# Performance work log

Measured on AMD Instinct MI355X. Metric: run time of the kernel, lower is better.

## Reference

```python
import numpy as np
import jax, jax.numpy as jnp
from jax import lax

D_MODEL = 1024
BATCH = 8
SEQ = 2048
DEPTH = 2

GRID_W = 64
CTX_LEN = 256
N_MIXERS = 2
N_HEADS = 16
HEAD_DIM = D_MODEL // N_HEADS
NA_KH = 8
NA_KW = 16
NA_QCB = NA_KW
NA_KCB = 2 * NA_KW
WA_KV_HEADS = 4
WA_GROUPS = N_HEADS // WA_KV_HEADS
WA_WINDOW = 128
WA_BLOCK = 128
D_FF = 2816
FFN_RES = 0.5
ROPE_BASE = 10000.0
N_MOD = 9
ALPHA = (2 * DEPTH) ** 0.25
BETA = (8 * DEPTH) ** -0.25
LN_EPS = 1e-5
NEG_INF = -1e30
N_NA_LAYERS = (DEPTH + 1) // 2
N_WA_LAYERS = DEPTH // 2


def layer_norm(x, g, b):
    xf = x.astype(jnp.float32)
    mu = jnp.mean(xf, axis=-1, keepdims=True)
    var = jnp.mean(jnp.square(xf - mu), axis=-1, keepdims=True)
    return ((xf - mu) * lax.rsqrt(var + LN_EPS)).astype(x.dtype) * g + b


def modulate(h, shift, scale):
    return h * (1.0 + scale) + shift


def swiglu(u, w_in, w_out):
    a, v = jnp.split(u @ w_in, 2, axis=-1)
    return (jax.nn.silu(a) * v) @ w_out


def ffn_sublayer(h, shift, scale, gate, w_in, w_out, g, b):
    y = swiglu(modulate(h, shift, scale), w_in, w_out)
    return layer_norm(ALPHA * h + FFN_RES * gate * y, g, b)


def axial_rope(x):
    S = x.shape[1]
    t = jnp.arange(S, dtype=jnp.int32)
    rows = (t // GRID_W).astype(jnp.float32)
    cols = (t % GRID_W).astype(jnp.float32)
    n = HEAD_DIM // 4
    inv_freq = ROPE_BASE ** (-jnp.arange(n, dtype=jnp.float32) / n)
    half = HEAD_DIM // 2

    def rot(xa, pos):
        ang = pos[:, None] * inv_freq[None, :]
        cos = jnp.cos(ang)[None, :, None, :].astype(x.dtype)
        sin = jnp.sin(ang)[None, :, None, :].astype(x.dtype)
        x1, x2 = xa[..., :n], xa[..., n:]
        return jnp.concatenate([x1 * cos - x2 * sin, x2 * cos + x1 * sin], axis=-1)

    return jnp.concatenate([rot(x[..., :half], rows), rot(x[..., half:], cols)], axis=-1)


def ctx_attention(qc, kc, vc, sink):
    B, C, H, d = qc.shape
    hk = kc.shape[2]
    g = H // hk
    qg = qc.reshape(B, C, hk, g, d)
    s = jnp.einsum('bqhgd,bkhd->bhgqk', qg, kc).astype(jnp.float32)
    if sink is not None:
        sk = jnp.broadcast_to(sink.astype(jnp.float32).reshape(1, hk, g, 1, 1), s.shape[:-1] + (1,))
        s = jnp.concatenate([s, sk], axis=-1)
    p = jax.nn.softmax(s, axis=-1)[..., :C].astype(vc.dtype)
    o = jnp.einsum('bhgqk,bkhd->bqhgd', p, vc)
    return o.reshape(B, C, H * d)


def neighborhood_attention(u_lat, u_ctx, w_qkv, w_o, rpb, with_ctx_out):
    B, S, _ = u_lat.shape
    C = u_ctx.shape[1]
    rows = S // GRID_W
    kh = min(NA_KH, rows)
    scale = HEAD_DIM ** -0.5
    qkv = (u_lat @ w_qkv).reshape(B, rows, GRID_W, 3, N_HEADS, HEAD_DIM)
    q = qkv[:, :, :, 0] * scale
    k = qkv[:, :, :, 1]
    v = qkv[:, :, :, 2]
    kvc = (u_ctx @ w_qkv[:, D_MODEL:]).reshape(B, C, 2, N_HEADS, HEAD_DIM)
    kc, vc = kvc[:, :, 0], kvc[:, :, 1]

    ncb = GRID_W // NA_QCB
    qcol = np.arange(GRID_W).reshape(ncb, NA_QCB)
    blk_start = np.clip(np.arange(ncb) * NA_QCB - NA_KW // 2, 0, GRID_W - NA_KCB)
    kcol = blk_start[:, None] + np.arange(NA_KCB)[None, :]
    win_start = np.clip(qcol - NA_KW // 2, 0, GRID_W - NA_KW)
    col_valid = (kcol[:, None, :] >= win_start[..., None]) & (kcol[:, None, :] < win_start[..., None] + NA_KW)
    col_off = np.clip(kcol[:, None, :] - qcol[..., None], -(NA_KW - 1), NA_KW - 1) + NA_KW - 1
    bias_cols = jnp.where(col_valid, rpb[:, :, col_off].astype(jnp.float32), NEG_INF)
    n_win = kh * NA_KCB

    def row_block(r):
        rs = jnp.clip(r - kh // 2, 0, rows - kh)
        q_r = lax.dynamic_index_in_dim(q, r, axis=1, keepdims=False).reshape(B, ncb, NA_QCB, N_HEADS, HEAD_DIM)
        k_r = lax.dynamic_slice_in_dim(k, rs, kh, axis=1)[:, :, kcol]
        v_r = lax.dynamic_slice_in_dim(v, rs, kh, axis=1)[:, :, kcol]
        row_idx = rs + jnp.arange(kh) - r + NA_KH - 1
        bias = jnp.take(bias_cols, row_idx, axis=1).transpose(0, 2, 3, 1, 4)[None]
        s_win = jnp.einsum('bcqhd,bicjhd->bhcqij', q_r, k_r).astype(jnp.float32) + bias
        s_win = s_win.reshape(B, N_HEADS, ncb, NA_QCB, n_win)
        s_ctx = jnp.einsum('bcqhd,bkhd->bhcqk', q_r, kc).astype(jnp.float32)
        p = jax.nn.softmax(jnp.concatenate([s_win, s_ctx], axis=-1), axis=-1).astype(v.dtype)
        p_win = p[..., :n_win].reshape(B, N_HEADS, ncb, NA_QCB, kh, NA_KCB)
        p_ctx = p[..., n_win:]
        o = (jnp.einsum('bhcqij,bicjhd->bcqhd', p_win, v_r)
             + jnp.einsum('bhcqk,bkhd->bcqhd', p_ctx, vc))
        return o.reshape(B, GRID_W, D_MODEL)

    out = lax.map(row_block, jnp.arange(rows, dtype=jnp.int32))
    y_lat = out.transpose(1, 0, 2, 3).reshape(B, S, D_MODEL) @ w_o
    y_ctx = None
    if with_ctx_out:
        qc = (u_ctx @ w_qkv[:, :D_MODEL]).reshape(B, C, N_HEADS, HEAD_DIM) * scale
        y_ctx = ctx_attention(qc, kc, vc, None) @ w_o
    return y_lat, y_ctx


def window_gqa(u_lat, u_ctx, w_qkv, w_o, sinks, with_ctx_out):
    B, S, _ = u_lat.shape
    C = u_ctx.shape[1]
    dq = N_HEADS * HEAD_DIM
    dkv = WA_KV_HEADS * HEAD_DIM
    scale = HEAD_DIM ** -0.5
    qkv = u_lat @ w_qkv
    q = axial_rope(qkv[..., :dq].reshape(B, S, N_HEADS, HEAD_DIM)) * scale
    k = axial_rope(qkv[..., dq:dq + dkv].reshape(B, S, WA_KV_HEADS, HEAD_DIM))
    v = qkv[..., dq + dkv:].reshape(B, S, WA_KV_HEADS, HEAD_DIM)
    kvc = u_ctx @ w_qkv[:, dq:]
    kc = kvc[..., :dkv].reshape(B, C, WA_KV_HEADS, HEAD_DIM)
    vc = kvc[..., dkv:].reshape(B, C, WA_KV_HEADS, HEAD_DIM)

    nb = S // WA_BLOCK
    pad = ((0, 0), (WA_BLOCK, WA_BLOCK), (0, 0), (0, 0))
    k_pad = jnp.pad(k, pad)
    v_pad = jnp.pad(v, pad)
    q_blk = q.reshape(B, nb, WA_BLOCK, WA_KV_HEADS, WA_GROUPS, HEAD_DIM)
    sink = sinks.astype(jnp.float32).reshape(1, WA_KV_HEADS, WA_GROUPS, 1, 1)
    qi = jnp.arange(WA_BLOCK, dtype=jnp.int32)
    kj = jnp.arange(3 * WA_BLOCK, dtype=jnp.int32)
    n_win = 3 * WA_BLOCK

    def band_block(b):
        qb = lax.dynamic_index_in_dim(q_blk, b, axis=1, keepdims=False)
        kb = lax.dynamic_slice_in_dim(k_pad, b * WA_BLOCK, n_win, axis=1)
        vb = lax.dynamic_slice_in_dim(v_pad, b * WA_BLOCK, n_win, axis=1)
        pos_q = b * WA_BLOCK + qi
        pos_k = (b - 1) * WA_BLOCK + kj
        valid = ((jnp.abs(pos_q[:, None] - pos_k[None, :]) <= WA_WINDOW)
                 & (pos_k >= 0)[None, :] & (pos_k < S)[None, :])
        s_win = jnp.where(valid, jnp.einsum('bqhgd,bkhd->bhgqk', qb, kb).astype(jnp.float32), NEG_INF)
        s_ctx = jnp.einsum('bqhgd,bkhd->bhgqk', qb, kc).astype(jnp.float32)
        s_sink = jnp.broadcast_to(sink, s_win.shape[:-1] + (1,))
        p = jax.nn.softmax(jnp.concatenate([s_win, s_ctx, s_sink], axis=-1), axis=-1).astype(v.dtype)
        o = (jnp.einsum('bhgqk,bkhd->bqhgd', p[..., :n_win], vb)
             + jnp.einsum('bhgqk,bkhd->bqhgd', p[..., n_win:n_win + C], vc))
        return o.reshape(B, WA_BLOCK, D_MODEL)

    out = lax.map(band_block, jnp.arange(nb, dtype=jnp.int32))
    y_lat = out.transpose(1, 0, 2, 3).reshape(B, S, D_MODEL) @ w_o
    y_ctx = None
    if with_ctx_out:
        qc = (u_ctx @ w_qkv[:, :dq]).reshape(B, C, N_HEADS, HEAD_DIM) * scale
        y_ctx = ctx_attention(qc, kc, vc, sinks) @ w_o
    return y_lat, y_ctx


def setup_inputs(seed: int = 0) -> dict:
    key = jax.random.key(seed)
    ks = jax.random.split(key, 16)
    f32 = jnp.float32
    dq = N_HEADS * HEAD_DIM
    dkv = WA_KV_HEADS * HEAD_DIM

    def nrm(k, shape, s):
        return jax.random.normal(k, shape, f32) * s

    return {
        "x": nrm(ks[0], (BATCH, SEQ, D_MODEL), 1.0),
        "c": nrm(ks[1], (BATCH, D_MODEL), 1.0),
        "ctx": nrm(ks[2], (BATCH, CTX_LEN, D_MODEL), 1.0),
        "c_ctx": nrm(ks[3], (D_MODEL,), 1.0),
        "w_mod": nrm(ks[4], (DEPTH, D_MODEL, N_MOD * D_MODEL), 0.5 * D_MODEL ** -0.5),
        "b_mod": nrm(ks[5], (DEPTH, N_MOD * D_MODEL), 0.02),
        "ln_g": 1.0 + nrm(ks[6], (DEPTH, 3, D_MODEL), 0.02),
        "ln_b": nrm(ks[7], (DEPTH, 3, D_MODEL), 0.02),
        "ffn_w_in": nrm(ks[8], (DEPTH, 2, D_MODEL, 2 * D_FF), D_MODEL ** -0.5),
        "ffn_w_out": nrm(ks[9], (DEPTH, 2, D_FF, D_MODEL), BETA * D_FF ** -0.5),
        "na_w_qkv": nrm(ks[10], (N_NA_LAYERS, D_MODEL, 3 * dq), D_MODEL ** -0.5),
        "na_w_o": nrm(ks[11], (N_NA_LAYERS, dq, D_MODEL), BETA * dq ** -0.5),
        "na_rpb": nrm(ks[12], (N_NA_LAYERS, N_HEADS, 2 * NA_KH - 1, 2 * NA_KW - 1), 0.1),
        "wa_w_qkv": nrm(ks[13], (N_WA_LAYERS, D_MODEL, dq + 2 * dkv), D_MODEL ** -0.5),
        "wa_w_o": nrm(ks[14], (N_WA_LAYERS, dq, D_MODEL), BETA * dq ** -0.5),
        "wa_sinks": nrm(ks[15], (N_WA_LAYERS, N_HEADS), 0.5),
    }


def reference(x, c, ctx, c_ctx, w_mod, b_mod, ln_g, ln_b, ffn_w_in, ffn_w_out,
              na_w_qkv, na_w_o, na_rpb, wa_w_qkv, wa_w_o, wa_sinks):
    h_lat, h_ctx = x, ctx
    silu_c = jax.nn.silu(c)
    silu_cc = jax.nn.silu(c_ctx)
    for i in range(DEPTH):
        ctx_needed = i < DEPTH - 1
        m_lat = jnp.split((silu_c @ w_mod[i] + b_mod[i])[:, None, :], N_MOD, axis=-1)
        m_ctx = jnp.split((silu_cc @ w_mod[i] + b_mod[i])[None, None, :], N_MOD, axis=-1)

        h_lat = ffn_sublayer(h_lat, m_lat[0], m_lat[1], m_lat[2], ffn_w_in[i, 0], ffn_w_out[i, 0], ln_g[i, 0], ln_b[i, 0])
        h_ctx = ffn_sublayer(h_ctx, m_ctx[0], m_ctx[1], m_ctx[2], ffn_w_in[i, 0], ffn_w_out[i, 0], ln_g[i, 0], ln_b[i, 0])

        u_lat = modulate(h_lat, m_lat[3], m_lat[4])
        u_ctx = modulate(h_ctx, m_ctx[3], m_ctx[4])
        j = i // N_MIXERS
        if i % N_MIXERS == 0:
            y_lat, y_ctx = neighborhood_attention(u_lat, u_ctx, na_w_qkv[j], na_w_o[j], na_rpb[j], ctx_needed)
        else:
            y_lat, y_ctx = window_gqa(u_lat, u_ctx, wa_w_qkv[j], wa_w_o[j], wa_sinks[j], ctx_needed)
        h_lat = layer_norm(ALPHA * h_lat + m_lat[5] * y_lat, ln_g[i, 1], ln_b[i, 1])

        h_lat = ffn_sublayer(h_lat, m_lat[6], m_lat[7], m_lat[8], ffn_w_in[i, 1], ffn_w_out[i, 1], ln_g[i, 2], ln_b[i, 2])
        if ctx_needed:
            h_ctx = layer_norm(ALPHA * h_ctx + m_ctx[5] * y_ctx, ln_g[i, 1], ln_b[i, 1])
            h_ctx = ffn_sublayer(h_ctx, m_ctx[6], m_ctx[7], m_ctx[8], ffn_w_in[i, 1], ffn_w_out[i, 1], ln_g[i, 2], ln_b[i, 2])
    return h_lat
```

## Files before the change

### kernel.hip

```cpp
#include <hip/hip_runtime.h>
#include <hip/hip_cooperative_groups.h>
#include <cstdio>
#include <cstdint>
namespace cg = cooperative_groups;
namespace pg8 {
#define PG8_LAS __attribute__((address_space(3)))
typedef unsigned short bf16_t;
typedef short bf16x8 __attribute__((ext_vector_type(8)));
typedef float f32x4 __attribute__((ext_vector_type(4)));
typedef unsigned u32x4 __attribute__((ext_vector_type(4)));
constexpr int BM = 256, BK = 64, HALF = 128, HTB = HALF * BK * 2  , STAGE_BYTES = 8 * HTB, NXCD = 8, WGM = 8;

__host__ __device__ __forceinline__ int lds_byte(int r, int c) { const int st = (r >> 4) * 2 + (c >> 5), rr = r & 15, cc = c & 31, ob = rr * 64 + cc * 2; return st * 1024 + (ob ^ (((ob >> 9) & 1) << 5)); }
__host__ __device__ __forceinline__ void stage_rc(int b, int& R, int& C) { const int st = b / 1024, sb = b % 1024, swz = sb ^ (((sb >> 9) & 1) << 5); R = (st >> 1) * 16 + swz / 64; C = (st & 1) * 32 + (swz % 64) / 2; }
__host__ __device__ __forceinline__ int perm32(int rho) { const int n = rho >> 4, i = rho & 15; return 8 * (i >> 2) + 4 * n + (i & 3); }

struct Unit { int pm, pn; };
struct Gemm { const bf16_t* A; const bf16_t* Bt; int M, N, K; };

struct StaticOrder {
    int nM, nN, nwg, G, c;
    __host__ __device__ void init(int M, int N, int G_, int c_) { nM = M / BM; nN = N / BM; nwg = nM * nN; G = G_; c = c_; }
    __host__ __device__ bool next(int i, Unit& u) const {
        const long L = (long)i * G + c; if (L >= nwg) return false;
// ... 78 lines not shown
                    if (dorope) {
                        f32x4 p0, p1;
#pragma unroll
                        for (int e = 0; e < 4; ++e) { p0[e] = __shfl_xor(v0[e], 32); p1[e] = __shfl_xor(v1[e], 32); }
                        const int t = row & 2047, pos = (wc & 1) ? (t & 63) : (t >> 6);
                        const f32x4* tp = (const f32x4*)(ropetab + (size_t)(pos * 16 + 8 * (fq & 1)) * 2);
                        const f32x4 c0 = tp[0], c1 = tp[1], c2 = tp[2], c3 = tp[3];
                        v0[0] = v0[0] * c0[0] + sgn * p0[0] * c0[1]; v0[1] = v0[1] * c0[2] + sgn * p0[1] * c0[3];
                        v0[2] = v0[2] * c1[0] + sgn * p0[2] * c1[1]; v0[3] = v0[3] * c1[2] + sgn * p0[3] * c1[3];
                        v1[0] = v1[0] * c2[0] + sgn * p1[0] * c2[1]; v1[1] = v1[1] * c2[2] + sgn * p1[1] * c2[3];
                        v1[2] = v1[2] * c3[0] + sgn * p1[2] * c3[1]; v1[3] = v1[3] * c3[2] + sgn * p1[3] * c3[3];
                    }
                    v0 = v0 * sc; v1 = v1 * sc;
                    u32x4 w; w.x = cvt_pk_bf16(v0[0], v0[1]); w.y = cvt_pk_bf16(v0[2], v0[3]); w.z = cvt_pk_bf16(v1[0], v1[1]); w.w = cvt_pk_bf16(v1[2], v1[3]);
                    *(u32x4*)(O + (size_t)row * ldc + col0) = w; }
        }
    }
};
template <class Epi, class Sched, bool ALIGN_EPI = false, bool SP2 = false>
__device__ __forceinline__ void gemm_phase(PG8_LAS unsigned char* lds, const Gemm g, const Sched& S, const Epi& E) {
    int tid_ = threadIdx.x; asm volatile("" : "+v"(tid_)); const int tid = tid_, wid = __builtin_amdgcn_readfirstlane(tid >> 6), lane = tid & 63, wr = wid >> 2, wc = wid & 3, fr = lane & 15, fq = lane >> 4;
    const int K = g.K, nt = K / BK;
    unsigned voffA[2], voffB[2];
#pragma unroll
    for (int i = 0; i < 2; ++i) { int R, C; stage_rc(tid * 16 + i * 8192, R, C); const int Rb = Epi::PERM ? ((R & ~31) + perm32(R & 31)) : R;
        voffA[i] = (unsigned)(R * K + C) * 2u; voffB[i] = (unsigned)(Rb * K + C) * 2u; }
    const size_t kstep = (size_t)(BK * 2);
    const size_t hstep = (size_t)HALF * K * 2;
    const size_t tstep = 2 * hstep;
    const unsigned ldsw = (unsigned)wid * 1024u;
    const int aoff = lds_byte(wr * 64 + fr, fq * 8), boff = lds_byte(wc * 32 + fr, fq * 8);
#define PG8_SA(b, h) (((b) * 2 + (h)) * HTB)
#define PG8_SB(b, h) ((4 + (b) * 2 + (h)) * HTB)
#define PG8_STAGE(bufoff, gbase, voff) do { _Pragma("unroll") for (int _i = 0; _i < 2; ++_i) \
        __builtin_amdgcn_global_load_lds((const unsigned*)((const char*)(gbase) + (voff)[_i]), (PG8_LAS unsigned*)(lds + (bufoff) + ldsw + _i * 8192), 16, 0, 0); } while (0)
#define PG8_LDA(dst, b, h) do { _Pragma("unroll") for (int m = 0; m < 4; ++m) _Pragma("unroll") for (int k = 0; k < 2; ++k) dst[m][k] = *(const PG8_LAS bf16x8*)(lds + PG8_SA(b, h) + aoff + m * 2048 + k * 1024); } while (0)
#define PG8_LDB(dst, b, h) do { _Pragma("unroll") for (int n = 0; n < 2; ++n) _Pragma("unroll") for (int k = 0; k < 2; ++k) dst[n][k] = *(const PG8_LAS bf16x8*)(lds + PG8_SB(b, h) + boff + n * 2048 + k * 1024); } while (0)
#define PG8_MMA(ai, bj, At, Bt) do { __builtin_amdgcn_s_setprio(1); _Pragma("unroll") for (int m = 0; m < 4; ++m) _Pragma("unroll") for (int n = 0; n < 2; ++n) _Pragma("unroll") for (int k = 0; k < 2; ++k) \
        acc[ai][bj][m][n] = __builtin_amdgcn_mfma_f32_16x16x32_bf16(Bt[n][k], At[m][k], acc[ai][bj][m][n], 0, 0, 0); __builtin_amdgcn_s_setprio(0); } while (0)
#define PG8_WAIT_V(n) asm volatile("s_waitcnt vmcnt(" #n ")" ::: "memory")
#define PG8_WAIT_L(n) asm volatile("s_waitcnt lgkmcnt(" #n ")" ::: "memory")
#define PG8_BAR __builtin_amdgcn_s_barrier()
#define PG8_SCHED __builtin_amdgcn_sched_barrier(0)
    Unit cur, nxt; int ui = 0;
    if (!S.next(0, cur)) return;
    f32x4 acc[2][2][4][2];
#pragma unroll
    for (int a = 0; a < 2; ++a)
#pragma unroll
        for (int b = 0; b < 2; ++b)
#pragma unroll
            for (int m = 0; m < 4; ++m)
#pragma unroll
                for (int n = 0; n < 2; ++n) acc[a][b][m][n] = (f32x4){0.f, 0.f, 0.f, 0.f};
    bf16x8 At[4][2], B0[2][2], B1[2][2];
    const char* cA = (const char*)g.A + (size_t)cur.pm * tstep; const char* cB = (const char*)g.Bt + (size_t)cur.pn * tstep;
    S.a_ready(cur);
    if constexpr (SP2) {
        PG8_STAGE(PG8_SB(0, 0), cB, voffB); PG8_STAGE(PG8_SB(0, 1), cB + hstep, voffB); PG8_STAGE(PG8_SA(0, 0), cA, voffA); PG8_STAGE(PG8_SA(0, 1), cA + hstep, voffA);
        if (wr == 1) PG8_BAR;
        PG8_WAIT_V(2); PG8_BAR;
        PG8_STAGE(PG8_SB(1, 0), cB + kstep, voffB); PG8_STAGE(PG8_SA(1, 0), cA + kstep, voffA); PG8_STAGE(PG8_SB(1, 1), cB + hstep + kstep, voffB);
        PG8_WAIT_V(6); PG8_BAR;
    } else {
        PG8_STAGE(PG8_SB(0, 0), cB, voffB); PG8_STAGE(PG8_SA(0, 0), cA, voffA); PG8_STAGE(PG8_SB(0, 1), cB + hstep, voffB); PG8_STAGE(PG8_SA(0, 1), cA + hstep, voffA);
        if (wr == 1) PG8_BAR;
        PG8_WAIT_V(4); PG8_BAR;
        PG8_STAGE(PG8_SB(1, 0), cB + kstep, voffB); PG8_STAGE(PG8_SA(1, 0), cA + kstep, voffA); PG8_STAGE(PG8_SB(1, 1), cB + hstep + kstep, voffB);
        PG8_WAIT_V(6); PG8_BAR;
    }
    for (;;) {
        const bool has_next = S.next(ui + 1, nxt);
        const char* nA = has_next ? (const char*)g.A + (size_t)nxt.pm * tstep : cA; const char* nB = has_next ? (const char*)g.Bt + (size_t)nxt.pn * tstep : cB;
        for (int t = 0; t < nt; t += 2) {
            const bool last = (t == nt - 2);
            const char* a1 = cA + (size_t)(t + 1) * kstep;
            const char* a2 = last ? nA : cA + (size_t)(t + 2) * kstep; const char* b2 = last ? nB : cB + (size_t)(t + 2) * kstep;
            const char* a3 = a2 + kstep; const char* b3 = b2 + kstep;
            if (last && has_next) S.a_ready(nxt);
            if constexpr (SP2) {
            PG8_LDB(B0, 0, 0); PG8_LDB(B1, 0, 1); PG8_SCHED; PG8_LDA(At, 0, 0); PG8_STAGE(PG8_SA(1, 1), a1 + hstep, voffA);
            PG8_WAIT_V(8); PG8_WAIT_L(0); PG8_BAR; PG8_MMA(0, 0, At, B0); PG8_MMA(0, 1, At, B1); PG8_BAR; PG8_SCHED;
            PG8_LDA(At, 0, 1); PG8_STAGE(PG8_SB(0, 0), b2, voffB); PG8_STAGE(PG8_SB(0, 1), b2 + hstep, voffB); PG8_STAGE(PG8_SA(0, 0), a2, voffA);
            PG8_WAIT_V(8); PG8_WAIT_L(0); PG8_BAR; PG8_MMA(1, 0, At, B0); PG8_MMA(1, 1, At, B1); PG8_BAR; PG8_SCHED;
            PG8_LDB(B0, 1, 0); PG8_LDB(B1, 1, 1); PG8_SCHED; PG8_LDA(At, 1, 0); PG8_STAGE(PG8_SA(0, 1), a2 + hstep, voffA);
            PG8_WAIT_V(8); PG8_WAIT_L(0); PG8_BAR; PG8_MMA(0, 0, At, B0); PG8_MMA(0, 1, At, B1); PG8_BAR; PG8_SCHED;
            PG8_LDA(At, 1, 1); PG8_STAGE(PG8_SB(1, 0), b3, voffB); PG8_STAGE(PG8_SB(1, 1), b3 + hstep, voffB); PG8_STAGE(PG8_SA(1, 0), a3, voffA);
            PG8_WAIT_V(8); PG8_WAIT_L(0); PG8_BAR; PG8_MMA(1, 0, At, B0); PG8_MMA(1, 1, At, B1); PG8_BAR; PG8_SCHED;
            } else {
            PG8_LDB(B0, 0, 0); PG8_SCHED; PG8_LDA(At, 0, 0); PG8_STAGE(PG8_SA(1, 1), a1 + hstep, voffA);
            PG8_WAIT_L(8); PG8_BAR; PG8_WAIT_L(0); PG8_MMA(0, 0, At, B0); PG8_BAR; PG8_SCHED;
            PG8_LDB(B1, 0, 1); PG8_STAGE(PG8_SB(0, 0), b2, voffB);
            PG8_BAR; PG8_WAIT_L(0); PG8_MMA(0, 1, At, B1); PG8_BAR;
            PG8_LDA(At, 0, 1); PG8_STAGE(PG8_SA(0, 0), a2, voffA);
            PG8_BAR; PG8_WAIT_L(0); PG8_MMA(1, 0, At, B0); PG8_BAR; PG8_SCHED;
            PG8_STAGE(PG8_SB(0, 1), b2 + hstep, voffB);
            PG8_WAIT_V(6); PG8_BAR; PG8_MMA(1, 1, At, B1); PG8_BAR;
            PG8_LDB(B0, 1, 0); PG8_SCHED; PG8_LDA(At, 1, 0); PG8_STAGE(PG8_SA(0, 1), a2 + hstep, voffA);
            PG8_WAIT_L(8); PG8_BAR; PG8_WAIT_L(0); PG8_MMA(0, 0, At, B0); PG8_BAR; PG8_SCHED;
            PG8_LDB(B1, 1, 1); PG8_STAGE(PG8_SB(1, 0), b3, voffB);
            PG8_BAR; PG8_WAIT_L(0); PG8_MMA(0, 1, At, B1); PG8_BAR;
            PG8_LDA(At, 1, 1); PG8_STAGE(PG8_SA(1, 0), a3, voffA);
            PG8_BAR; PG8_WAIT_L(0); PG8_MMA(1, 0, At, B0); PG8_BAR; PG8_SCHED;
            PG8_STAGE(PG8_SB(1, 1), b3 + hstep, voffB);
            PG8_WAIT_V(6); PG8_BAR; PG8_MMA(1, 1, At, B1); PG8_BAR;
            }
        }
        if constexpr (ALIGN_EPI) { if (wr == 0) PG8_BAR; }
        if constexpr (!Epi::AFTER_DRAIN) { E(acc, cur, wr, wc, fr, fq); S.done(cur); }
        if (!has_next) break;
#pragma unroll
        for (int a = 0; a < 2; ++a)
#pragma unroll
            for (int b = 0; b < 2; ++b)
#pragma unroll
                for (int m = 0; m < 4; ++m)
#pragma unroll
                    for (int n = 0; n < 2; ++n) acc[a][b][m][n] = (f32x4){0.f, 0.f, 0.f, 0.f};
        cur = nxt; cA = nA; cB = nB; ++ui;
        if constexpr (ALIGN_EPI) { if (wr == 1) PG8_BAR; }
    }
    PG8_WAIT_V(0);
    if constexpr (!ALIGN_EPI) { if (wr == 0) PG8_BAR; }
    PG8_BAR;
    if constexpr (Epi::AFTER_DRAIN) { E.fused(acc, cur, wr, wc, fr, fq, lds, wid, lane); S.done(cur); }
#undef PG8_SA
#undef PG8_SB
#undef PG8_STAGE
#undef PG8_LDA
#undef PG8_LDB
#undef PG8_MMA
#undef PG8_WAIT_V
#undef PG8_WAIT_L
#undef PG8_BAR
#undef PG8_SCHED
}
}
#define LAS __attribute__((address_space(3)))
typedef unsigned short bf16;
typedef float f32x4 __attribute__((ext_vector_type(4)));
typedef float f32x2 __attribute__((ext_vector_type(2)));
typedef float f32x16 __attribute__((ext_vector_type(16)));
typedef short bf16x8 __attribute__((ext_vector_type(8)));
typedef short s16x4 __attribute__((ext_vector_type(4)));
typedef unsigned u32x4 __attribute__((ext_vector_type(4)));
typedef unsigned u32x2 __attribute__((ext_vector_type(2)));
using pg8::cvt_pk_bf16;
#define LDS_WAIT() asm volatile("s_waitcnt lgkmcnt(0)" ::: "memory")
#define CFENCE() asm volatile("" ::: "memory")

constexpr int DM = 1024, NB = 8, SEQ = 2048, CTX = 256, ML = NB * SEQ, MC = NB * CTX, MT = ML + MC, FF = 2816, NMOD = 9 * DM;
constexpr float ALPHA = 1.41421356237309515f, LN_EPS = 1e-5f, LOG2E = 1.4426950408889634f, QSCALE = 0.125f * 1.4426950408889634f;
constexpr size_t MiB = 1u << 20;
constexpr size_t WS_ROPE = 0, WS_MOD = 1 * MiB, WS_WIN = 2 * MiB, WS_WOUT = 46 * MiB, WS_NAQKV = 68 * MiB, WS_NAO = 74 * MiB, WS_WAQKV = 76 * MiB, WS_WAO = 79 * MiB;
constexpr size_t WS_H = 82 * MiB, WS_U = 154 * MiB, WS_HID = 190 * MiB, WS_QKV = 190 * MiB, WS_END = 298 * MiB;
constexpr size_t WIN_BYTES = (size_t)5632 * 1024 * 2, WOUT_BYTES = (size_t)1024 * 2816 * 2;
static_assert(WS_WIN + 4 * WIN_BYTES <= WS_WOUT && WS_WOUT + 4 * WOUT_BYTES <= WS_NAQKV && WS_H + (size_t)MT * DM * 4 <= WS_U && WS_U + (size_t)MT * DM * 2 <= WS_HID, "ws map");
static_assert(WS_HID + (size_t)MT * FF * 2 <= WS_END && WS_QKV + (size_t)MT * 3072 * 2 <= WS_END, "ws map");
constexpr int LDS_BYTES = 147456, NTHREADS = 512, NWAVES = 8;

struct Args { const float* in[16]; float* out; unsigned char* ws; };

__device__ __forceinline__ float wave_sum(float v) {
#pragma unroll
    for (int o = 1; o < 64; o <<= 1) v += __shfl_xor(v, o);
    return v;
}
__device__ __forceinline__ float silu_f(float x) { return x / (1.0f + __expf(-x)); }

__device__ __forceinline__ void transpose_item(const float* __restrict__ W, int K, int N, bf16* WT, int k0, int n0, int drow0, LAS float* scr, int lane) {
    const float* src = W + (size_t)(k0 + (lane >> 4)) * N + n0 + 4 * (lane & 15);
    f32x4 v[16];
#pragma unroll
    for (int i = 0; i < 16; ++i) v[i] = *(const f32x4*)(src + (size_t)(4 * i) * N);
#pragma unroll
    for (int i = 0; i < 16; ++i) { LAS float* d = scr + ((lane >> 4) + 4 * i) * 65 + 4 * (lane & 15); d[0] = v[i][0]; d[1] = v[i][1]; d[2] = v[i][2]; d[3] = v[i][3]; }
    LDS_WAIT();
    const int c = lane & 7;
#pragma unroll
    for (int j = 0; j < 8; ++j) { const int n = (lane >> 3) + 8 * j; const LAS float* s = scr + (8 * c) * 65 + n;
        u32x4 o; o.x = cvt_pk_bf16(s[0], s[65]); o.y = cvt_pk_bf16(s[2 * 65], s[3 * 65]); o.z = cvt_pk_bf16(s[4 * 65], s[5 * 65]); o.w = cvt_pk_bf16(s[6 * 65], s[7 * 65]);
        *(u32x4*)(WT + (size_t)(drow0 + n) * K + k0 + 8 * c) = o; }
    LDS_WAIT();
}
__device__ __forceinline__ void transpose_mat_item(const float* W, int K, int N, bf16* WT, bool swi, int r, LAS float* scr, int lane) {
    const int nblk = N >> 6, kb = r / nblk, nb = r - kb * nblk, n0 = nb * 64;
    int drow0 = n0;
    if (swi) { const int half = n0 >= FF ? 1 : 0, nn = n0 - half * FF; drow0 = (nn >> 7) * 256 + half * 128 + (nn & 127); }
    transpose_item(W, K, N, WT, kb * 64, n0, drow0, scr, lane);
}
__device__ __forceinline__ void mod_item(int item, const float* c, const float* cctx, const float* wmod, const float* bmod, float* MOD, LAS unsigned char* lds, int tid, int wave, int lane) {
    const int l = item / 72, nb = item - l * 72, n0 = nb * 128;
    LAS float* sc = (LAS float*)lds;
    LAS float* red = sc + 9 * 1024;
    for (int i = tid; i < 9 * 1024; i += NTHREADS) { const int mi = i >> 10, k = i & 1023; const float x = mi < 8 ? c[mi * 1024 + k] : cctx[k]; sc[i] = silu_f(x); }
    __syncthreads();
    float a0[9], a1[9];
#pragma unroll
    for (int mi = 0; mi < 9; ++mi) { a0[mi] = 0.f; a1[mi] = 0.f; }
    const float* wp = wmod + ((size_t)l * 1024 + wave * 128) * NMOD + n0 + 2 * lane;
    const LAS float* sp = sc + wave * 128;
#pragma unroll 8
    for (int k = 0; k < 128; ++k) { const f32x2 w = *(const f32x2*)(wp + (size_t)k * NMOD);
#pragma unroll
        for (int mi = 0; mi < 9; ++mi) { const float s = sp[mi * 1024 + k]; a0[mi] += s * w[0]; a1[mi] += s * w[1]; } }
#pragma unroll
    for (int mi = 0; mi < 9; ++mi) { red[(wave * 9 + mi) * 128 + 2 * lane] = a0[mi]; red[(wave * 9 + mi) * 128 + 2 * lane + 1] = a1[mi]; }
    __syncthreads();
    for (int i = tid; i < 9 * 128; i += NTHREADS) { const int mi = i >> 7, j = i & 127; float s = 0.f;
#pragma unroll
        for (int w = 0; w < 8; ++w) s += red[(w * 9 + mi) * 128 + j];
        MOD[((size_t)l * 9 + mi) * NMOD + n0 + j] = s + bmod[l * NMOD + n0 + j]; }
    __syncthreads();
}
__device__ __forceinline__ void modulate_rows(const float* xlat, const float* xctx, const float* MODl, int shift_idx, bf16* U, int gw, int NGW, int lane) {
    for (int row = gw; row < MT; row += NGW) {
        const float* src = row < ML ? xlat + (size_t)row * DM : xctx + (size_t)(row - ML) * DM;
        const int mi = row < ML ? (row >> 11) : 8;
        const float* sh = MODl + (size_t)mi * NMOD + shift_idx * DM; const float* scl = sh + DM;
#pragma unroll
        for (int j = 0; j < 4; ++j) { const int cc = 4 * lane + 256 * j;
            const f32x4 x = *(const f32x4*)(src + cc), s = *(const f32x4*)(sh + cc), sc = *(const f32x4*)(scl + cc);
            const f32x4 u = x * (sc + 1.0f) + s;
            u32x2 w; w.x = cvt_pk_bf16(u[0], u[1]); w.y = cvt_pk_bf16(u[2], u[3]);
            *(u32x2*)(U + (size_t)row * DM + cc) = w; }
    }
}
__device__ __forceinline__ void ln_rows(float* H, int nrows, const float* g, const float* b, float* outp, const float* MODn, int shift_idx, bf16* U, int gw, int NGW, int lane) {
    for (int row = gw; row < nrows; row += NGW) {
        const float* p = H + (size_t)row * DM;
        f32x4 v[4]; float s = 0.f;
#pragma unroll
        for (int j = 0; j < 4; ++j) { v[j] = *(const f32x4*)(p + 4 * lane + 256 * j); s += (v[j][0] + v[j][1]) + (v[j][2] + v[j][3]); }
        const float mean = wave_sum(s) * (1.0f / DM); float s2 = 0.f;
#pragma unroll
        for (int j = 0; j < 4; ++j) { v[j] = v[j] - mean; s2 += (v[j][0] * v[j][0] + v[j][1] * v[j][1]) + (v[j][2] * v[j][2] + v[j][3] * v[j][3]); }
        const float rstd = 1.0f / sqrtf(wave_sum(s2) * (1.0f / DM) + LN_EPS);
        const int mi = row < ML ? (row >> 11) : 8;
        float* op = (outp ? outp : H) + (size_t)row * DM;
#pragma unroll
        for (int j = 0; j < 4; ++j) { const int cc = 4 * lane + 256 * j;
            const f32x4 h = v[j] * rstd * *(const f32x4*)(g + cc) + *(const f32x4*)(b + cc);
            *(f32x4*)(op + cc) = h;
            if (MODn) { const float* sh = MODn + (size_t)mi * NMOD + shift_idx * DM;
                const f32x4 u = h * (*(const f32x4*)(sh + DM + cc) + 1.0f) + *(const f32x4*)(sh + cc);
                u32x2 w; w.x = cvt_pk_bf16(u[0], u[1]); w.y = cvt_pk_bf16(u[2], u[3]);
                *(u32x2*)(U + (size_t)row * DM + cc) = w; } }
    }
}

template <int KIND>
__device__ __forceinline__ void tile_desc(int t, int b, int rs, int r, int qt, int jlo, int& krow0, int& mtype, int& aux) {
    if (t < 8) { krow0 = ML + b * CTX + 32 * t; mtype = 0; aux = 0; return; }
    const int w = t - 8;
    if (KIND == 0) { const int i = w >> 1, half = w & 1; krow0 = b * SEQ + (rs + i) * 64 + 32 * half; mtype = 1; aux = (rs + i - r + 7) * 2 + half; }
    else { const int j = jlo + w, kt = qt - 4 + j; krow0 = b * SEQ + 32 * kt; mtype = (j == 0) ? 2 : ((j == 8) ? 3 : 0); aux = 0; }
}
template <int KIND>
__device__ __forceinline__ void attn_wave_unit(const bf16* __restrict__ QKV, int pitch, int colQ, int colK, int colV, int qrow0, int b, int r, int qt,
                                               const float* bias_src, bf16* __restrict__ O, int ocol, LAS unsigned char* wlds, int lane) {
    const int n = lane & 31, hh = lane >> 5;
    bf16x8 qf[4];
    { const bf16* qp = QKV + (size_t)(qrow0 + n) * pitch + colQ + 32 * hh;
#pragma unroll
      for (int ks = 0; ks < 4; ++ks) qf[ks] = *(const bf16x8*)(qp + 8 * ks); }
    LAS float* tb = (LAS float*)(wlds + 4096) + 64;
    if (KIND == 0) { for (int i = lane; i < 465; i += 64) tb[i] = bias_src[i] * LOG2E; LDS_WAIT(); }
    const int rs = (KIND == 0) ? min(max(r - 4, 0), 24) : 0;
    int jlo = 0, nt = 8;
    if (KIND == 0) nt = 24;
    if (KIND == 1) { jlo = max(0, 4 - qt); const int jhi = min(8, 67 - qt); nt = 8 + (jhi - jlo + 1); }
    const int qc = 32 * qt + n, wsn = min(max(qc - 8, 0), 48);
    f32x16 o0, o1;
#pragma unroll
    for (int i = 0; i < 16; ++i) { o0[i] = 0.f; o1[i] = 0.f; }
    float mrun = -INFINITY, lrun = 0.f;
    const int vrow = lane >> 3, vch = lane & 7;
    const int g16 = lane >> 4, i16 = lane & 15;
    const int traddr = ((4 * (g16 >> 1) + (i16 >> 2)) * 128) + (16 * (g16 & 1) + 4 * (i16 & 3)) * 2;
    bf16x8 kn[4]; u32x4 vn[4]; int mtype_n, aux_n;
#define ATT_LOAD(t_) do { int krow0_; tile_desc<KIND>((t_), b, rs, r, qt, jlo, krow0_, mtype_n, aux_n); \
        const bf16* kp_ = QKV + (size_t)(krow0_ + n) * pitch + colK + 32 * hh; \
        _Pragma("unroll") for (int ks = 0; ks < 4; ++ks) kn[ks] = *(const bf16x8*)(kp_ + 8 * ks); \
        const bf16* vp_ = QKV + (size_t)(krow0_ + vrow) * pitch + colV + 8 * vch; \
        _Pragma("unroll") for (int i = 0; i < 4; ++i) vn[i] = *(const u32x4*)(vp_ + (size_t)(8 * i) * pitch); } while (0)
    ATT_LOAD(0);
    for (int t = 0; t < nt; ++t) {
        bf16x8 kf[4]; u32x4 vc[4];
#pragma unroll
        for (int i = 0; i < 4; ++i) { kf[i] = kn[i]; vc[i] = vn[i]; }
        const int mtype = mtype_n, aux = aux_n;
        if (t + 1 < nt) ATT_LOAD(t + 1);
        f32x16 s;
#pragma unroll
        for (int i = 0; i < 16; ++i) s[i] = 0.f;
#pragma unroll
        for (int ks = 0; ks < 4; ++ks) s = __builtin_amdgcn_mfma_f32_32x32x16_bf16(kf[ks], qf[ks], s, 0, 0, 0);
        if (KIND == 0 && mtype == 1) {
            const int half = aux & 1, brow = aux >> 1;
            const int kc0 = 32 * half + 4 * hh;
            const LAS float* tp = tb + brow * 31 + (kc0 - qc + 15);
#pragma unroll
            for (int i = 0; i < 16; ++i) { const int ko = (i & 3) + 8 * (i >> 2); const bool valid = (unsigned)(kc0 + ko - wsn) < 16u; const float bv = tp[ko]; s[i] = valid ? s[i] + bv : -INFINITY; }
        }
        if (KIND == 1 && mtype == 2) {
#pragma unroll
            for (int i = 0; i < 16; ++i) { const int kk = (i & 3) + 8 * (i >> 2) + 4 * hh; s[i] = (kk >= n) ? s[i] : -INFINITY; }
        }
        if (KIND == 1 && mtype == 3) {
#pragma unroll
            for (int i = 0; i < 16; ++i) { const int kk = (i & 3) + 8 * (i >> 2) + 4 * hh; s[i] = (kk <= n) ? s[i] : -INFINITY; }
        }
        float tm = s[0];
#pragma unroll
        for (int i = 1; i < 16; ++i) tm = fmaxf(tm, s[i]);
        tm = fmaxf(tm, __shfl_xor(tm, 32));
        const float mnew = fmaxf(mrun, tm);
        const float alpha = __builtin_amdgcn_exp2f(mrun - mnew);
        float ps = 0.f;
#pragma unroll
        for (int i = 0; i < 16; ++i) { s[i] = __builtin_amdgcn_exp2f(s[i] - mnew); ps += s[i]; }
        ps += __shfl_xor(ps, 32);
        lrun = lrun * alpha + ps; mrun = mnew;
#pragma unroll
        for (int i = 0; i < 16; ++i) { o0[i] *= alpha; o1[i] *= alpha; }
        bf16x8 pf[2];
#pragma unroll
        for (int s2 = 0; s2 < 2; ++s2) { u32x4 w; w.x = cvt_pk_bf16(s[8 * s2 + 0], s[8 * s2 + 1]); w.y = cvt_pk_bf16(s[8 * s2 + 2], s[8 * s2 + 3]); w.z = cvt_pk_bf16(s[8 * s2 + 4], s[8 * s2 + 5]); w.w = cvt_pk_bf16(s[8 * s2 + 6], s[8 * s2 + 7]);
            pf[s2] = __builtin_bit_cast(bf16x8, w); }
        CFENCE();
#pragma unroll
        for (int i = 0; i < 4; ++i) *(LAS u32x4*)(wlds + (vrow + 8 * i) * 128 + 16 * vch) = vc[i];
        CFENCE();
        bf16x8 vf[2][2];
#pragma unroll
        for (int db = 0; db < 2; ++db)
#pragma unroll
            for (int s2 = 0; s2 < 2; ++s2) {
                const s16x4 lo = __builtin_amdgcn_ds_read_tr16_b64_v4i16((LAS s16x4*)(wlds + traddr + (16 * s2) * 128 + 64 * db));
                const s16x4 hi = __builtin_amdgcn_ds_read_tr16_b64_v4i16((LAS s16x4*)(wlds + traddr + (16 * s2 + 8) * 128 + 64 * db));
                bf16x8 f; f[0] = lo[0]; f[1] = lo[1]; f[2] = lo[2]; f[3] = lo[3]; f[4] = hi[0]; f[5] = hi[1]; f[6] = hi[2]; f[7] = hi[3];
                vf[db][s2] = f; }
        CFENCE();
        o0 = __builtin_amdgcn_mfma_f32_32x32x16_bf16(vf[0][0], pf[0], o0, 0, 0, 0);
        o0 = __builtin_amdgcn_mfma_f32_32x32x16_bf16(vf[0][1], pf[1], o0, 0, 0, 0);
        o1 = __builtin_amdgcn_mfma_f32_32x32x16_bf16(vf[1][0], pf[0], o1, 0, 0, 0);
        o1 = __builtin_amdgcn_mfma_f32_32x32x16_bf16(vf[1][1], pf[1], o1, 0, 0, 0);
    }
#undef ATT_LOAD
    if (KIND == 1) lrun += __builtin_amdgcn_exp2f(bias_src[0] * LOG2E - mrun);
    const float inv = 1.0f / lrun;
    bf16* op = O + (size_t)(qrow0 + n) * DM + ocol + 4 * hh;
#pragma unroll
    for (int g4 = 0; g4 < 4; ++g4) {
        u32x2 w0; w0.x = cvt_pk_bf16(o0[4 * g4 + 0] * inv, o0[4 * g4 + 1] * inv); w0.y = cvt_pk_bf16(o0[4 * g4 + 2] * inv, o0[4 * g4 + 3] * inv);
        u32x2 w1; w1.x = cvt_pk_bf16(o1[4 * g4 + 0] * inv, o1[4 * g4 + 1] * inv); w1.y = cvt_pk_bf16(o1[4 * g4 + 2] * inv, o1[4 * g4 + 3] * inv);
        *(u32x2*)(op + 8 * g4) = w0; *(u32x2*)(op + 32 + 8 * g4) = w1; }
    CFENCE();
}

__global__ void __launch_bounds__(NTHREADS) fwd_megakernel(Args a) {
    extern __shared__ __attribute__((aligned(16))) unsigned char lds_raw[];
    cg::grid_group grid = cg::this_grid();
    LAS unsigned char* lds = (LAS unsigned char*)lds_raw;
    const int tid = threadIdx.x, lane = tid & 63, wave = __builtin_amdgcn_readfirstlane(tid >> 6);
    const int G = gridDim.x, bx = blockIdx.x;
    const int gw = bx * NWAVES + wave, NGW = G * NWAVES;
    unsigned char* ws = a.ws;
    const float* x = a.in[0]; const float* cvec = a.in[1]; const float* ctx = a.in[2]; const float* cctx = a.in[3];
    const float* wmod = a.in[4]; const float* bmod = a.in[5]; const float* lng = a.in[6]; const float* lnb = a.in[7];
    const float* wfin = a.in[8]; const float* wfout = a.in[9]; const float* naqkv = a.in[10]; const float* nao = a.in[11]; const float* narpb = a.in[12];
    const float* waqkv = a.in[13]; const float* wao = a.in[14]; const float* wasink = a.in[15];
    float* ROPE = (float*)(ws + WS_ROPE); float* MOD = (float*)(ws + WS_MOD);
    bf16* WIN = (bf16*)(ws + WS_WIN); bf16* WOUT = (bf16*)(ws + WS_WOUT);
    bf16* NAQKV = (bf16*)(ws + WS_NAQKV); bf16* NAO = (bf16*)(ws + WS_NAO); bf16* WAQKV = (bf16*)(ws + WS_WAQKV); bf16* WAO = (bf16*)(ws + WS_WAO);
    float* H = (float*)(ws + WS_H); bf16* U = (bf16*)(ws + WS_U); bf16* HID = (bf16*)(ws + WS_HID); bf16* QKV = (bf16*)(ws + WS_QKV);
    bf16* ATTO = U;

    for (int it = bx; it < 144; it += G) mod_item(it, cvec, cctx, wmod, bmod, MOD, lds, tid, wave, lane);
    if (bx == G - 1) { for (int i = tid; i < 1024; i += NTHREADS) { const int pos = i >> 4, f = i & 15; const float inv = __builtin_amdgcn_exp2f(-(float)f * 0.8304820237218406f);
            const float ang = (float)pos * inv; ROPE[2 * i] = __cosf(ang); ROPE[2 * i + 1] = __sinf(ang); } }
    {
        LAS float* scr = (LAS float*)(lds + wave * 16640);
        constexpr int I_IN = 16 * 88, I_OUT = 44 * 16, I_NAQ = 16 * 48, I_O = 16 * 16, I_WAQ = 16 * 24;
        constexpr int NITEMS = 4 * I_IN + 4 * I_OUT + I_NAQ + I_O + I_WAQ + I_O;
        for (int it = gw; it < NITEMS; it += NGW) {
            int r = it;
            if (r < 4 * I_IN) { const int mtx = r / I_IN; transpose_mat_item(wfin + (size_t)mtx * 1024 * 5632, 1024, 5632, WIN + (size_t)mtx * 5632 * 1024, true, r - mtx * I_IN, scr, lane); continue; } r -= 4 * I_IN;
            if (r < 4 * I_OUT) { const int mtx = r / I_OUT; transpose_mat_item(wfout + (size_t)mtx * 2816 * 1024, 2816, 1024, WOUT + (size_t)mtx * 1024 * 2816, false, r - mtx * I_OUT, scr, lane); continue; } r -= 4 * I_OUT;
            if (r < I_NAQ) { transpose_mat_item(naqkv, 1024, 3072, NAQKV, false, r, scr, lane); continue; } r -= I_NAQ;
            if (r < I_O) { transpose_mat_item(nao, 1024, 1024, NAO, false, r, scr, lane); continue; } r -= I_O;
            if (r < I_WAQ) { transpose_mat_item(waqkv, 1024, 1536, WAQKV, false, r, scr, lane); continue; } r -= I_WAQ;
            transpose_mat_item(wao, 1024, 1024, WAO, false, r, scr, lane);
        }
    }
    grid.sync();
    modulate_rows(x, ctx, MOD, 0, U, gw, NGW, lane);
    grid.sync();

#pragma unroll 1
    for (int step = 0; step < 4; ++step) {
        const int layer = step >> 1, sub = step & 1;
        int lane_o = threadIdx.x; asm volatile("" : "+v"(lane_o)); const int lane = lane_o & 63;
        const int Mrows = (step == 3) ? ML : MT;
        const float* MODl = MOD + (size_t)layer * 9 * NMOD;
        {
            pg8::Gemm g{U, WIN + (size_t)step * 5632 * 1024, Mrows, 5632, 1024}; pg8::StaticOrder S; S.init(Mrows, 5632, G, bx);
            pg8::EpiSwiGLU E{HID, FF};
            pg8::gemm_phase<pg8::EpiSwiGLU, pg8::StaticOrder, true, true>(lds, g, S, E);
        }
        grid.sync();
        {
            pg8::Gemm g{HID, WOUT + (size_t)step * 1024 * 2816, Mrows, 1024, FF}; pg8::StaticOrder S; S.init(Mrows, 1024, G, bx);
            pg8::EpiRes E{step == 0 ? x : H, step == 0 ? ctx : H + (size_t)ML * DM, H, MODl + (sub ? 8 : 2) * DM, 0.5f, ALPHA};
            pg8::gemm_phase<pg8::EpiRes, pg8::StaticOrder, true, true>(lds, g, S, E);
        }
        grid.sync();
        {
            const int lnidx = layer * 3 + (sub ? 2 : 0);
            const float* MODn = sub == 0 ? MODl : (layer == 0 ? MOD + (size_t)9 * NMOD : nullptr);
            ln_rows(H, Mrows, lng + lnidx * DM, lnb + lnidx * DM, step == 3 ? a.out : nullptr, MODn, sub == 0 ? 3 : 0, U, gw, NGW, lane);
        }
        if (step == 3) break;
        grid.sync();
        if (sub == 0) {
            {
                const int Nq = layer == 0 ? 3072 : 1536;
                pg8::Gemm g{U, layer == 0 ? NAQKV : WAQKV, MT, Nq, 1024}; pg8::StaticOrder S; S.init(MT, Nq, G, bx);
                pg8::EpiQKV E{QKV, Nq, QSCALE, layer == 0 ? 0 : 1280, ROPE};
                pg8::gemm_phase<pg8::EpiQKV, pg8::StaticOrder, true, true>(lds, g, S, E);
            }
            grid.sync();
            {
                LAS unsigned char* wlds = lds + wave * 8192;
                if (layer == 0) {
                    for (int bu = bx; bu < 1152; bu += G) {
                        if (bu < 1024) { const int b = bu & 7, rest = bu >> 3, h = rest >> 3, r = (rest & 7) * 4 + (wave >> 1), qt = wave & 1;
                            attn_wave_unit<0>(QKV, 3072, h * 64, 1024 + h * 64, 2048 + h * 64, b * SEQ + r * 64 + 32 * qt, b, r, qt, narpb + h * 465, ATTO, h * 64, wlds, lane); }
                        else { const int cu = bu - 1024, b = cu & 7, h = cu >> 3;
                            attn_wave_unit<2>(QKV, 3072, h * 64, 1024 + h * 64, 2048 + h * 64, ML + b * CTX + 32 * wave, b, 0, 0, nullptr, ATTO, h * 64, wlds, lane); }
                    }
                } else {
                    for (int bu = bx; bu < 1024; bu += G) { const int b = bu & 7, rest = bu >> 3, kvh = rest >> 5, qp = rest & 31, h = 4 * kvh + (wave & 3), qt = 2 * qp + (wave >> 2);
                        attn_wave_unit<1>(QKV, 1536, h * 64, 1024 + kvh * 64, 1280 + kvh * 64, b * SEQ + 32 * qt, b, 0, qt, wasink + h, ATTO, h * 64, wlds, lane); }
                }
            }
            grid.sync();
            const int M2 = layer == 0 ? MT : ML;
            {
                pg8::Gemm g{ATTO, layer == 0 ? NAO : WAO, M2, 1024, 1024}; pg8::StaticOrder S; S.init(M2, 1024, G, bx);
                pg8::EpiRes E{H, H + (size_t)ML * DM, H, MODl + 5 * DM, 1.0f, ALPHA};
                pg8::gemm_phase<pg8::EpiRes, pg8::StaticOrder, true, true>(lds, g, S, E);
            }
            grid.sync();
            ln_rows(H, M2, lng + (layer * 3 + 1) * DM, lnb + (layer * 3 + 1) * DM, nullptr, MODl, 6, U, gw, NGW, lane);
            grid.sync();
        }
    }
}

extern "C" void kernel_launch(void* const* d_in, const int* in_sizes, int n_in, void* d_out, int out_size, void* d_ws, size_t ws_size, hipStream_t stream) {
    static int grid = 0;
    if (grid == 0) {
        if (n_in != 16 || ws_size < WS_END) { fprintf(stderr, "kernel_launch: expected 16 inputs and >= %zu bytes of workspace (got %d, %zu)\n", (size_t)WS_END, n_in, ws_size); grid = -1; return; }
        int dev = 0, cus = 0, per_cu = 0;
        hipGetDevice(&dev);
        hipDeviceGetAttribute(&cus, hipDeviceAttributeMultiprocessorCount, dev);
        if (hipFuncSetAttribute((const void*)fwd_megakernel, hipFuncAttributeMaxDynamicSharedMemorySize, LDS_BYTES) != hipSuccess) { fprintf(stderr, "kernel_launch: hipFuncSetAttribute failed\n"); grid = -1; return; }
        if (hipOccupancyMaxActiveBlocksPerMultiprocessor(&per_cu, (const void*)fwd_megakernel, NTHREADS, LDS_BYTES) != hipSuccess || per_cu < 1) { fprintf(stderr, "kernel_launch: occupancy query failed (%d)\n", per_cu); grid = -1; return; }
        grid = cus * per_cu;
    }
    if (grid < 0) return;
    Args a{};
    for (int i = 0; i < 16; ++i) a.in[i] = (const float*)d_in[i];
    a.out = (float*)d_out; a.ws = (unsigned char*)d_ws;
    void* args[] = {&a};
    hipError_t e = hipLaunchCooperativeKernel((const void*)fwd_megakernel, dim3(grid), dim3(NTHREADS), args, LDS_BYTES, stream);
    if (e != hipSuccess) fprintf(stderr, "kernel_launch: cooperative launch failed: %s (grid %d)\n", hipGetErrorString(e), grid);
}
```

Before: 2.764 ms.

## Replace cooperative grid.sync with hierarchical per-XCD atomic barrier

Swaps most cooperative-groups grid syncs for a custom two-level barrier. Blocks first arrive on a per-XCD counter, then one representative per XCD meets at a top-level counter, and the release propagates back through per-XCD generation words, with a spin timeout as a safety escape. The goal is to cut the latency and cross-die atomic contention of a flat grid barrier across the many phases of the megakernel. It also adds REP_* repeat loops, all set to 1, that look like timing scaffolding. The risk is memory-ordering correctness, and the timeout can break out of the barrier silently.

```diff
diff --git a/kernel.hip b/kernel.hip
--- a/kernel.hip
+++ b/kernel.hip
@@ -254,12 +254,16 @@
 constexpr int DM = 1024, NB = 8, SEQ = 2048, CTX = 256, ML = NB * SEQ, MC = NB * CTX, MT = ML + MC, FF = 2816, NMOD = 9 * DM;
 constexpr float ALPHA = 1.41421356237309515f, LN_EPS = 1e-5f, LOG2E = 1.4426950408889634f, QSCALE = 0.125f * 1.4426950408889634f;
 constexpr size_t MiB = 1u << 20;
+constexpr int LDS_BYTES = 147456;
+constexpr size_t WS_BAR = 512 * 1024;
+constexpr int LDS_BARST = LDS_BYTES - 64;
 constexpr size_t WS_ROPE = 0, WS_MOD = 1 * MiB, WS_WIN = 2 * MiB, WS_WOUT = 46 * MiB, WS_NAQKV = 68 * MiB, WS_NAO = 74 * MiB, WS_WAQKV = 76 * MiB, WS_WAO = 79 * MiB;
 constexpr size_t WS_H = 82 * MiB, WS_U = 154 * MiB, WS_HID = 190 * MiB, WS_QKV = 190 * MiB, WS_END = 298 * MiB;
 constexpr size_t WIN_BYTES = (size_t)5632 * 1024 * 2, WOUT_BYTES = (size_t)1024 * 2816 * 2;
 static_assert(WS_WIN + 4 * WIN_BYTES <= WS_WOUT && WS_WOUT + 4 * WOUT_BYTES <= WS_NAQKV && WS_H + (size_t)MT * DM * 4 <= WS_U && WS_U + (size_t)MT * DM * 2 <= WS_HID, "ws map");
 static_assert(WS_HID + (size_t)MT * FF * 2 <= WS_END && WS_QKV + (size_t)MT * 3072 * 2 <= WS_END, "ws map");
-constexpr int LDS_BYTES = 147456, NTHREADS = 512, NWAVES = 8;
+constexpr int NTHREADS = 512, NWAVES = 8;
+constexpr int REP_PRO = 1, REP_ATT = 1, REP_G1 = 1, REP_SYNC = 1, REP_QKV = 1;
 
 struct Args { const float* in[16]; float* out; unsigned char* ws; };
 
@@ -459,6 +463,74 @@
         u32x2 w1; w1.x = cvt_pk_bf16(o1[4 * g4 + 0] * inv, o1[4 * g4 + 1] * inv); w1.y = cvt_pk_bf16(o1[4 * g4 + 2] * inv, o1[4 * g4 + 3] * inv);
         *(u32x2*)(op + 8 * g4) = w0; *(u32x2*)(op + 32 + 8 * g4) = w1; }
     CFENCE();
+}
+
+#define XB_TMO      128
+#define XB_XCNT(j)  (256  + 64 * (j))
+#define XB_XSUB(j)  (1280 + 64 * (j))
+#define XB_XGEN(j)  (2304 + 64 * (j))
+#define XB_TOP      3328
+#define XB_TOPGEN   3392
+#define XCD_BAR_WORDS 3456
+#define XB_SPIN_CAP (1u << 18)
+
+__device__ __forceinline__ unsigned xb_ld(unsigned* p)              { return __hip_atomic_load(p, __ATOMIC_RELAXED, __HIP_MEMORY_SCOPE_AGENT); }
+__device__ __forceinline__ unsigned xb_add(unsigned* p, unsigned v) { return __hip_atomic_fetch_add(p, v, __ATOMIC_RELAXED, __HIP_MEMORY_SCOPE_AGENT); }
+__device__ __forceinline__ unsigned xb_xcc_id() { return (unsigned)__builtin_amdgcn_s_getreg((3 << 11) | 20) & 0xFu; }
+#define XB_SPIN(cond, bar) do { unsigned _sp = 0; while (cond) { __builtin_amdgcn_s_sleep(1); \
+    if ((++_sp & 255u) == 0u) { if (xb_ld(&(bar)[XB_TMO])) break; if (_sp > XB_SPIN_CAP) { atomicAdd(&(bar)[XB_TMO], 1u); break; } } } } while (0)
+
+struct XcdBarrier {
+    unsigned* bar; unsigned x;
+    volatile LAS unsigned* st;
+};
+
+__device__ __forceinline__ XcdBarrier xcd_barrier_post(unsigned* bar, volatile LAS unsigned* st) {
+    XcdBarrier b; b.bar = bar; b.x = xb_xcc_id(); b.st = st;
+    if (threadIdx.x == 0) (void)xb_add(&bar[XB_XCNT(b.x)], 1u);
+    return b;
+}
+__device__ __forceinline__ void xcd_barrier_complete(unsigned* bar, unsigned x, unsigned& nloc, unsigned& nx) {
+    const unsigned G = gridDim.x * gridDim.y * gridDim.z;
+    unsigned sum, cnt, mine, sp = 0u;
+    for (;;) {
+        sum = 0u; cnt = 0u; mine = 0u;
+#pragma unroll
+        for (unsigned j = 0; j < 16; ++j) { const unsigned c = xb_ld(&bar[XB_XCNT(j)]); sum += c; cnt += (c > 0u) ? 1u : 0u; mine = (j == x) ? c : mine; }
+        if (sum == G) break;
+        __builtin_amdgcn_s_sleep(1);
+        if ((++sp & 255u) == 0u) { if (xb_ld(&bar[XB_TMO])) break; if (sp > XB_SPIN_CAP) { atomicAdd(&bar[XB_TMO], 1u); break; } }
+    }
+    nloc = mine > 0u ? mine : 1u; nx = cnt > 0u ? cnt : 1u;
+}
+
+__device__ __forceinline__ void xcd_barrier(const XcdBarrier& b) {
+    asm volatile("s_waitcnt vmcnt(0)" ::: "memory");
+    __syncthreads();
+    if (threadIdx.x == 0) {
+        unsigned* bar = b.bar;
+        __builtin_amdgcn_s_waitcnt(0);
+        unsigned nloc = b.st[0], nx = b.st[1];
+        if (nloc == 0u) { xcd_barrier_complete(bar, b.x, nloc, nx); b.st[0] = nloc; b.st[1] = nx; }
+        const unsigned old = xb_add(&bar[XB_XSUB(b.x)], 1u);
+        const unsigned gen = old / nloc;
+        if (old + 1u == (gen + 1u) * nloc) {
+            __builtin_amdgcn_fence(__ATOMIC_RELEASE, "agent");
+            asm volatile("s_waitcnt vmcnt(0)" ::: "memory");
+            const unsigned og = xb_add(&bar[XB_TOP], 1u);
+            const unsigned tg = og / nx;
+            if (og + 1u == (tg + 1u) * nx) xb_add(&bar[XB_TOPGEN], 1u);
+            else XB_SPIN(xb_ld(&bar[XB_TOPGEN]) == tg, bar);
+            __builtin_amdgcn_fence(__ATOMIC_ACQUIRE, "agent");
+            xb_add(&bar[XB_XGEN(b.x)], 1u);
+            asm volatile("s_waitcnt vmcnt(0)" ::: "memory");
+        } else {
+            XB_SPIN(xb_ld(&bar[XB_XGEN(b.x)]) == gen, bar);
+            __builtin_amdgcn_fence(__ATOMIC_ACQUIRE, "agent");
+            asm volatile("s_waitcnt vmcnt(0)" ::: "memory");
+        }
+    }
+    __syncthreads();
 }
 
 __global__ void __launch_bounds__(NTHREADS) fwd_megakernel(Args a) {
@@ -479,6 +551,12 @@
     float* H = (float*)(ws + WS_H); bf16* U = (bf16*)(ws + WS_U); bf16* HID = (bf16*)(ws + WS_HID); bf16* QKV = (bf16*)(ws + WS_QKV);
     bf16* ATTO = U;
 
+    unsigned* barw = (unsigned*)(ws + WS_BAR);
+    volatile LAS unsigned* barst = (volatile LAS unsigned*)(lds + LDS_BARST);
+    if (bx == 0) { for (int i = tid; i < XCD_BAR_WORDS; i += NTHREADS) __hip_atomic_store(barw + i, 0u, __ATOMIC_RELAXED, __HIP_MEMORY_SCOPE_AGENT); }
+    if (tid == 0) { barst[0] = 0u; barst[1] = 0u; }
+    __syncthreads();
+    for (int rep = 0; rep < REP_PRO; ++rep) {
     for (int it = bx; it < 144; it += G) mod_item(it, cvec, cctx, wmod, bmod, MOD, lds, tid, wave, lane);
     if (bx == G - 1) { for (int i = tid; i < 1024; i += NTHREADS) { const int pos = i >> 4, f = i & 15; const float inv = __builtin_amdgcn_exp2f(-(float)f * 0.8304820237218406f);
             const float ang = (float)pos * inv; ROPE[2 * i] = __cosf(ang); ROPE[2 * i + 1] = __sinf(ang); } }
@@ -496,9 +574,13 @@
             transpose_mat_item(wao, 1024, 1024, WAO, false, r, scr, lane);
         }
     }
+    __syncthreads();
+    }
     grid.sync();
+    const XcdBarrier xb = xcd_barrier_post(barw, barst);
+    for (int rep = 1; rep < REP_SYNC; ++rep) xcd_barrier(xb);
     modulate_rows(x, ctx, MOD, 0, U, gw, NGW, lane);
-    grid.sync();
+    xcd_barrier(xb);
 
 #pragma unroll 1
     for (int step = 0; step < 4; ++step) {
@@ -506,34 +588,34 @@
         int lane_o = threadIdx.x; asm volatile("" : "+v"(lane_o)); const int lane = lane_o & 63;
         const int Mrows = (step == 3) ? ML : MT;
         const float* MODl = MOD + (size_t)layer * 9 * NMOD;
-        {
+        for (int rep = 0; rep < REP_G1; ++rep) {
             pg8::Gemm g{U, WIN + (size_t)step * 5632 * 1024, Mrows, 5632, 1024}; pg8::StaticOrder S; S.init(Mrows, 5632, G, bx);
             pg8::EpiSwiGLU E{HID, FF};
             pg8::gemm_phase<pg8::EpiSwiGLU, pg8::StaticOrder, true, true>(lds, g, S, E);
         }
-        grid.sync();
+        xcd_barrier(xb);
         {
             pg8::Gemm g{HID, WOUT + (size_t)step * 1024 * 2816, Mrows, 1024, FF}; pg8::StaticOrder S; S.init(Mrows, 1024, G, bx);
             pg8::EpiRes E{step == 0 ? x : H, step == 0 ? ctx : H + (size_t)ML * DM, H, MODl + (sub ? 8 : 2) * DM, 0.5f, ALPHA};
             pg8::gemm_phase<pg8::EpiRes, pg8::StaticOrder, true, true>(lds, g, S, E);
         }
-        grid.sync();
+        xcd_barrier(xb);
         {
             const int lnidx = layer * 3 + (sub ? 2 : 0);
             const float* MODn = sub == 0 ? MODl : (layer == 0 ? MOD + (size_t)9 * NMOD : nullptr);
             ln_rows(H, Mrows, lng + lnidx * DM, lnb + lnidx * DM, step == 3 ? a.out : nullptr, MODn, sub == 0 ? 3 : 0, U, gw, NGW, lane);
         }
         if (step == 3) break;
-        grid.sync();
+        xcd_barrier(xb);
         if (sub == 0) {
-            {
+            for (int rep = 0; rep < REP_QKV; ++rep) {
                 const int Nq = layer == 0 ? 3072 : 1536;
                 pg8::Gemm g{U, layer == 0 ? NAQKV : WAQKV, MT, Nq, 1024}; pg8::StaticOrder S; S.init(MT, Nq, G, bx);
                 pg8::EpiQKV E{QKV, Nq, QSCALE, layer == 0 ? 0 : 1280, ROPE};
                 pg8::gemm_phase<pg8::EpiQKV, pg8::StaticOrder, true, true>(lds, g, S, E);
             }
-            grid.sync();
-            {
+            xcd_barrier(xb);
+            for (int rep = 0; rep < REP_ATT; ++rep) {
                 LAS unsigned char* wlds = lds + wave * 8192;
                 if (layer == 0) {
                     for (int bu = bx; bu < 1152; bu += G) {
@@ -547,16 +629,16 @@
                         attn_wave_unit<1>(QKV, 1536, h * 64, 1024 + kvh * 64, 1280 + kvh * 64, b * SEQ + 32 * qt, b, 0, qt, wasink + h, ATTO, h * 64, wlds, lane); }
                 }
             }
-            grid.sync();
+            xcd_barrier(xb);
             const int M2 = layer == 0 ? MT : ML;
             {
                 pg8::Gemm g{ATTO, layer == 0 ? NAO : WAO, M2, 1024, 1024}; pg8::StaticOrder S; S.init(M2, 1024, G, bx);
                 pg8::EpiRes E{H, H + (size_t)ML * DM, H, MODl + 5 * DM, 1.0f, ALPHA};
                 pg8::gemm_phase<pg8::EpiRes, pg8::StaticOrder, true, true>(lds, g, S, E);
             }
-            grid.sync();
+            xcd_barrier(xb);
             ln_rows(H, M2, lng + (layer * 3 + 1) * DM, lnb + (layer * 3 + 1) * DM, nullptr, MODl, 6, U, gw, NGW, lane);
-            grid.sync();
+            xcd_barrier(xb);
         }
     }
 }
```

Result: faster. 2.330 ms (-15.7%).
